# Optimization experiments

Measured on AMD Instinct MI355X. Metric: run time of the kernel, lower is better.

Reference implementation:

```python
"""Hybrid decoder layer (1 layer): parallel head groups (Hymba-style) of a chunked causal
gMLP spatial-gating mixer and an mLSTM matrix-memory mixer, sharing one RMSNorm, one
combined input projection and one output projection, followed by a PEER product-key
expert-retrieval channel mixer and a final RMSNorm.

Inputs:  x (BATCH, SEQ, D_MODEL) float32 plus learned parameters (see setup_inputs).
Output:  (BATCH, SEQ, D_MODEL).
"""
import jax, jax.numpy as jnp
from jax import lax
import numpy as np

D_MODEL = 2048
BATCH = 4
SEQ = 8192
DEPTH = 1

EPS = 1e-6
GM_HEADS = 8
GM_HEAD_DIM = 128
GM_W = GM_HEADS * GM_HEAD_DIM
GM_CHUNK = 128
ML_HEADS = 4
ML_QK_DIM = 128
ML_V_DIM = 256
ML_QK_W = ML_HEADS * ML_QK_DIM
ML_W = ML_HEADS * ML_V_DIM
ML_CHUNK = 128
ML_CONV = 4
MIX_W = GM_W + ML_W
SPLITS = [GM_W, GM_W, ML_QK_W, ML_QK_W, ML_W, ML_W, ML_HEADS, ML_HEADS]
PROJ_W = sum(SPLITS)
PEER_HEADS = 8
PEER_QDIM = 128
PEER_HALF = PEER_QDIM // 2
N_KEYS = 128
N_EXPERTS = N_KEYS * N_KEYS
PEER_TOPK = 16
PEER_TOKENS = 128


def rmsnorm(x, g):
    xf = x.astype(jnp.float32)
    y = xf * lax.rsqrt(jnp.mean(xf * xf, axis=-1, keepdims=True) + EPS)
    return (y * g.astype(jnp.float32)).astype(x.dtype)


def head_rmsnorm(y, g, n_heads):
    shp = y.shape
    yh = y.reshape(shp[:-1] + (n_heads, shp[-1] // n_heads))
    return rmsnorm(yh, g.reshape(n_heads, -1)).reshape(shp)


def causal_depthwise_conv(x, w, b):
    c = x.shape[-1]
    y = lax.conv_general_dilated(x, w[:, None, :].astype(x.dtype), window_strides=(1,),
                                 padding=[(w.shape[0] - 1, 0)],
                                 dimension_numbers=("NWC", "WIO", "NWC"),
                                 feature_group_count=c)
    return y + b.astype(x.dtype)


def mlstm_chunk_step(carry, inp):
    """One chunk of the stabilised chunkwise-parallel mLSTM.
    carry: C (B,H,dk,dv), n (B,H,dk), m (B,H) -- stabilised states (true = exp(m)*state)
    inp: q,k (B,H,L,dk), v (B,H,L,dv), ig, lf (B,H,L) log input / log forget gates."""
    C, n, m = carry
    q, k, v, ig, lf = inp
    L = q.shape[2]
    causal = jnp.tril(jnp.ones((L, L), dtype=bool))
    b = jnp.cumsum(lf, axis=-1)
    dmat = b[..., :, None] - b[..., None, :] + ig[..., None, :]
    dmat = jnp.where(causal, dmat, -jnp.inf)
    inter = b + m[..., None]
    m_t = jnp.maximum(inter, jnp.max(dmat, axis=-1))
    w_intra = jnp.exp(dmat - m_t[..., None])
    a_inter = jnp.exp(inter - m_t)
    s = jnp.einsum("bhtd,bhsd->bhts", q, k) * w_intra
    num = jnp.einsum("bhts,bhsv->bhtv", s, v) + a_inter[..., None] * jnp.einsum("bhtd,bhdv->bhtv", q, C)
    den = jnp.sum(s, axis=-1) + a_inter * jnp.einsum("bhtd,bhd->bht", q, n)
    h = num / jnp.maximum(jnp.abs(den), jnp.exp(-m_t))[..., None]
    b_end = b[..., -1]
    g = b_end[..., None] - b + ig
    m_new = jnp.maximum(b_end + m, jnp.max(g, axis=-1))
    ws = jnp.exp(g - m_new[..., None])
    ac = jnp.exp(b_end + m - m_new)
    C_new = ac[..., None, None] * C + jnp.einsum("bhs,bhsd,bhsv->bhdv", ws, k, v)
    n_new = ac[..., None] * n + jnp.einsum("bhs,bhsd->bhd", ws, k)
    return (C_new, n_new, m_new), h


def setup_inputs(seed: int = 0) -> dict:
    key = jax.random.key(seed)
    ks = jax.random.split(key, 24)
    f32 = jnp.float32
    nrm = lambda k, shp, s: jax.random.normal(k, shp, f32) * s
    gain = lambda k, n: 1.0 + 0.02 * jax.random.normal(k, (n,), f32)
    tri = jnp.tril(jnp.ones((GM_CHUNK, GM_CHUNK), f32))
    return {
        "x": jax.random.normal(ks[0], (BATCH, SEQ, D_MODEL), f32),
        "norm1_g": gain(ks[1], D_MODEL),
        "w_in": nrm(ks[2], (D_MODEL, PROJ_W), D_MODEL ** -0.5),
        "gm_vnorm_g": gain(ks[3], GM_W),
        "w_spatial": nrm(ks[4], (GM_HEADS, GM_CHUNK, GM_CHUNK), 0.5 * GM_CHUNK ** -0.5) * tri,
        "b_spatial": 1.0 + 0.01 * jax.random.normal(ks[5], (GM_HEADS, GM_CHUNK), f32),
        "ml_conv_w": nrm(ks[6], (ML_CONV, 2 * ML_QK_W), ML_CONV ** -0.5),
        "ml_conv_b": nrm(ks[7], (2 * ML_QK_W,), 0.01),
        "ml_b_i": nrm(ks[8], (ML_HEADS,), 0.1),
        "ml_b_f": jnp.linspace(3.0, 6.0, ML_HEADS, dtype=f32) + nrm(ks[9], (ML_HEADS,), 0.1),
        "gm_out_g": gain(ks[10], GM_W),
        "ml_out_g": gain(ks[11], ML_W),
        "w_out": nrm(ks[12], (MIX_W, D_MODEL), MIX_W ** -0.5),
        "norm2_g": gain(ks[13], D_MODEL),
        "peer_wq": nrm(ks[14], (D_MODEL, PEER_HEADS * PEER_QDIM), D_MODEL ** -0.5),
        "peer_k1": nrm(ks[15], (PEER_HEADS, N_KEYS, PEER_HALF), PEER_HALF ** -0.5),
        "peer_k2": nrm(ks[16], (PEER_HEADS, N_KEYS, PEER_HALF), PEER_HALF ** -0.5),
        "peer_u": nrm(ks[17], (N_EXPERTS, D_MODEL), D_MODEL ** -0.5),
        "peer_v": nrm(ks[18], (N_EXPERTS, D_MODEL), (PEER_HEADS * PEER_TOPK) ** -0.5),
        "final_g": gain(ks[19], D_MODEL),
    }


def reference(x, norm1_g, w_in, gm_vnorm_g, w_spatial, b_spatial, ml_conv_w, ml_conv_b,
              ml_b_i, ml_b_f, gm_out_g, ml_out_g, w_out, norm2_g, peer_wq, peer_k1,
              peer_k2, peer_u, peer_v, final_g):
    B, S, D = x.shape
    f32 = jnp.float32
    for _layer in range(DEPTH):
        h = rmsnorm(x, norm1_g)
        proj = h @ w_in.astype(h.dtype)
        idx = np.cumsum(SPLITS)[:-1].tolist()
        p_u, p_v, p_q, p_k, p_mv, p_o, p_i, p_f = jnp.split(proj, idx, axis=-1)

        nc_g = S // GM_CHUNK
        u = jax.nn.gelu(p_u)
        vg = rmsnorm(jax.nn.gelu(p_v), gm_vnorm_g)
        vc = vg.reshape(B, nc_g, GM_CHUNK, GM_HEADS, GM_HEAD_DIM)
        causal = jnp.tril(jnp.ones((GM_CHUNK, GM_CHUNK), dtype=bool))
        ws_m = jnp.where(causal, w_spatial, 0.0).astype(vc.dtype)
        mixed = jnp.einsum("hts,bcshd->bcthd", ws_m, vc) + b_spatial.T.astype(vc.dtype)[None, None, :, :, None]
        y_gm = u * mixed.reshape(B, S, GM_W)

        qk = jax.nn.silu(causal_depthwise_conv(jnp.concatenate([p_q, p_k], axis=-1), ml_conv_w, ml_conv_b))
        q, k = jnp.split(qk.astype(f32), 2, axis=-1)
        q = q.reshape(B, S, ML_HEADS, ML_QK_DIM)
        k = k.reshape(B, S, ML_HEADS, ML_QK_DIM) * (ML_QK_DIM ** -0.5)
        v = p_mv.astype(f32).reshape(B, S, ML_HEADS, ML_V_DIM)
        ig = p_i.astype(f32) + ml_b_i.astype(f32)
        lf = jax.nn.log_sigmoid(p_f.astype(f32) + ml_b_f.astype(f32))
        nc_m = S // ML_CHUNK
        to_c = lambda a: jnp.transpose(a.reshape(B, nc_m, ML_CHUNK, ML_HEADS, a.shape[-1]), (1, 0, 3, 2, 4))
        to_cg = lambda a: jnp.transpose(a.reshape(B, nc_m, ML_CHUNK, ML_HEADS), (1, 0, 3, 2))
        init = (jnp.zeros((B, ML_HEADS, ML_QK_DIM, ML_V_DIM), f32),
                jnp.zeros((B, ML_HEADS, ML_QK_DIM), f32),
                jnp.zeros((B, ML_HEADS), f32))
        _, hs = lax.scan(mlstm_chunk_step, init, (to_c(q), to_c(k), to_c(v), to_cg(ig), to_cg(lf)))
        h_ml = jnp.transpose(hs, (1, 0, 3, 2, 4)).reshape(B, S, ML_W).astype(x.dtype)
        y_ml = jax.nn.sigmoid(p_o) * h_ml

        y_mix = jnp.concatenate([head_rmsnorm(y_gm, gm_out_g, GM_HEADS),
                                 head_rmsnorm(y_ml, ml_out_g, ML_HEADS)], axis=-1)
        x = x + y_mix @ w_out.astype(y_mix.dtype)

        h2 = rmsnorm(x, norm2_g)
        T = B * S
        hb = h2.reshape(T // PEER_TOKENS, PEER_TOKENS, D)

        def peer_block(xc):
            qp = (xc @ peer_wq.astype(xc.dtype)).reshape(PEER_TOKENS, PEER_HEADS, PEER_QDIM)
            q1, q2 = qp[..., :PEER_HALF], qp[..., PEER_HALF:]
            s1 = jnp.einsum("thd,hnd->thn", q1, peer_k1.astype(xc.dtype)).astype(f32)
            s2 = jnp.einsum("thd,hnd->thn", q2, peer_k2.astype(xc.dtype)).astype(f32)
            v1, i1 = lax.top_k(s1, PEER_TOPK)
            v2, i2 = lax.top_k(s2, PEER_TOPK)
            cand_s = (v1[..., :, None] + v2[..., None, :]).reshape(PEER_TOKENS, PEER_HEADS, PEER_TOPK * PEER_TOPK)
            cand_i = (i1[..., :, None] * N_KEYS + i2[..., None, :]).reshape(PEER_TOKENS, PEER_HEADS, PEER_TOPK * PEER_TOPK)
            sv, pos = lax.top_k(cand_s, PEER_TOPK)
            eidx = jnp.take_along_axis(cand_i, pos, axis=-1)
            gate = jax.nn.softmax(sv, axis=-1).astype(xc.dtype)
            u_sel = peer_u.astype(xc.dtype)[eidx]
            v_sel = peer_v.astype(xc.dtype)[eidx]
            act = jax.nn.gelu(jnp.einsum("td,thkd->thk", xc, u_sel))
            return jnp.einsum("thk,thkd->td", gate * act, v_sel)

        y_peer = lax.map(peer_block, hb).reshape(B, S, D)
        x = x + y_peer
    return rmsnorm(x, final_g)
```

## Files before the change

kernel.hip:

```cpp
#include <hip/hip_runtime.h>
#include <hip/hip_cooperative_groups.h>
#include <cstdio>
#include <cstdint>
namespace cg = cooperative_groups;
namespace pg8 {
#define PG8_LAS __attribute__((address_space(3)))
typedef unsigned short bf16_t;
typedef short bf16x8 __attribute__((ext_vector_type(8)));
typedef float f32x4 __attribute__((ext_vector_type(4)));
typedef unsigned u32x4 __attribute__((ext_vector_type(4)));
constexpr int BM = 256, BK = 64, HALF = 128, HTB = HALF * BK * 2  , STAGE_BYTES = 8 * HTB, NXCD = 8, WGM = 8;

__host__ __device__ __forceinline__ int lds_byte(int r, int c) { const int st = (r >> 4) * 2 + (c >> 5), rr = r & 15, cc = c & 31, ob = rr * 64 + cc * 2; return st * 1024 + (ob ^ (((ob >> 9) & 1) << 5)); }
__host__ __device__ __forceinline__ void stage_rc(int b, int& R, int& C) { const int st = b / 1024, sb = b % 1024, swz = sb ^ (((sb >> 9) & 1) << 5); R = (st >> 1) * 16 + swz / 64; C = (st & 1) * 32 + (swz % 64) / 2; }
__host__ __device__ __forceinline__ int perm32(int rho) { const int n = rho >> 4, i = rho & 15; return 8 * (i >> 2) + 4 * n + (i & 3); }

struct Unit { int pm, pn; };
struct Gemm { const bf16_t* A; const bf16_t* Bt; int M, N, K; };

struct StaticOrder {
    int nM, nN, nwg, G, c;
    __host__ __device__ void init(int M, int N, int G_, int c_) { nM = M / BM; nN = N / BM; nwg = nM * nN; G = G_; c = c_; }
    __host__ __device__ bool next(int i, Unit& u) const {
        const long L = (long)i * G + c; if (L >= nwg) return false;
// ... 10 lines not shown
    const int tid = threadIdx.x, wid = __builtin_amdgcn_readfirstlane(tid >> 6), lane = tid & 63, wr = wid >> 2, wc = wid & 3, fr = lane & 15, fq = lane >> 4;
    const int K = g.K, nt = K / BK;
    unsigned voffA[2], voffB[2];
#pragma unroll
    for (int i = 0; i < 2; ++i) { int R, C; stage_rc(tid * 16 + i * 8192, R, C); const int Rb = Epi::PERM ? ((R & ~31) + perm32(R & 31)) : R;
        voffA[i] = (unsigned)(R * K + C) * 2u; voffB[i] = (unsigned)(Rb * K + C) * 2u; }
    const size_t kstep = (size_t)(BK * 2);
    const size_t hstep = (size_t)HALF * K * 2;
    const size_t tstep = 2 * hstep;
    const unsigned ldsw = (unsigned)wid * 1024u;
    const int aoff = lds_byte(wr * 64 + fr, fq * 8), boff = lds_byte(wc * 32 + fr, fq * 8);
#define PG8_SA(b, h) (((b) * 2 + (h)) * HTB)
#define PG8_SB(b, h) ((4 + (b) * 2 + (h)) * HTB)
#define PG8_STAGE(bufoff, gbase, voff) do { _Pragma("unroll") for (int _i = 0; _i < 2; ++_i) \
        __builtin_amdgcn_global_load_lds((const unsigned*)((const char*)(gbase) + (voff)[_i]), (PG8_LAS unsigned*)(lds + (bufoff) + ldsw + _i * 8192), 16, 0, 0); } while (0)
#define PG8_LDA(dst, b, h) do { _Pragma("unroll") for (int m = 0; m < 4; ++m) _Pragma("unroll") for (int k = 0; k < 2; ++k) dst[m][k] = *(const PG8_LAS bf16x8*)(lds + PG8_SA(b, h) + aoff + m * 2048 + k * 1024); } while (0)
#define PG8_LDB(dst, b, h) do { _Pragma("unroll") for (int n = 0; n < 2; ++n) _Pragma("unroll") for (int k = 0; k < 2; ++k) dst[n][k] = *(const PG8_LAS bf16x8*)(lds + PG8_SB(b, h) + boff + n * 2048 + k * 1024); } while (0)
#define PG8_MMA(ai, bj, At, Bt) do { __builtin_amdgcn_s_setprio(1); _Pragma("unroll") for (int m = 0; m < 4; ++m) _Pragma("unroll") for (int n = 0; n < 2; ++n) _Pragma("unroll") for (int k = 0; k < 2; ++k) \
        acc[ai][bj][m][n] = __builtin_amdgcn_mfma_f32_16x16x32_bf16(Bt[n][k], At[m][k], acc[ai][bj][m][n], 0, 0, 0); __builtin_amdgcn_s_setprio(0); } while (0)
#define PG8_WAIT_V(n) asm volatile("s_waitcnt vmcnt(" #n ")" ::: "memory")
#define PG8_WAIT_L(n) asm volatile("s_waitcnt lgkmcnt(" #n ")" ::: "memory")
#define PG8_BAR __builtin_amdgcn_s_barrier()
#define PG8_SCHED __builtin_amdgcn_sched_barrier(0)
    Unit cur, nxt; int ui = 0;
    if (!S.next(0, cur)) return;
    f32x4 acc[2][2][4][2];
#pragma unroll
    for (int a = 0; a < 2; ++a)
#pragma unroll
        for (int b = 0; b < 2; ++b)
#pragma unroll
            for (int m = 0; m < 4; ++m)
#pragma unroll
                for (int n = 0; n < 2; ++n) acc[a][b][m][n] = (f32x4){0.f, 0.f, 0.f, 0.f};
    bf16x8 At[4][2], B0[2][2], B1[2][2];
    const char* cA = (const char*)g.A + (size_t)cur.pm * tstep; const char* cB = (const char*)g.Bt + (size_t)cur.pn * tstep;
    S.a_ready(cur);
    if constexpr (SP2) {
        PG8_STAGE(PG8_SB(0, 0), cB, voffB); PG8_STAGE(PG8_SB(0, 1), cB + hstep, voffB); PG8_STAGE(PG8_SA(0, 0), cA, voffA); PG8_STAGE(PG8_SA(0, 1), cA + hstep, voffA);
        if (wr == 1) PG8_BAR;
        PG8_WAIT_V(2); PG8_BAR;
        PG8_STAGE(PG8_SB(1, 0), cB + kstep, voffB); PG8_STAGE(PG8_SA(1, 0), cA + kstep, voffA); PG8_STAGE(PG8_SB(1, 1), cB + hstep + kstep, voffB);
        PG8_WAIT_V(6); PG8_BAR;
    } else {
        PG8_STAGE(PG8_SB(0, 0), cB, voffB); PG8_STAGE(PG8_SA(0, 0), cA, voffA); PG8_STAGE(PG8_SB(0, 1), cB + hstep, voffB); PG8_STAGE(PG8_SA(0, 1), cA + hstep, voffA);
        if (wr == 1) PG8_BAR;
        PG8_WAIT_V(4); PG8_BAR;
        PG8_STAGE(PG8_SB(1, 0), cB + kstep, voffB); PG8_STAGE(PG8_SA(1, 0), cA + kstep, voffA); PG8_STAGE(PG8_SB(1, 1), cB + hstep + kstep, voffB);
        PG8_WAIT_V(6); PG8_BAR;
    }
    for (;;) {
        const bool has_next = S.next(ui + 1, nxt);
        const char* nA = has_next ? (const char*)g.A + (size_t)nxt.pm * tstep : cA; const char* nB = has_next ? (const char*)g.Bt + (size_t)nxt.pn * tstep : cB;
        for (int t = 0; t < nt; t += 2) {
            const bool last = (t == nt - 2);
            const char* a1 = cA + (size_t)(t + 1) * kstep;
            const char* a2 = last ? nA : cA + (size_t)(t + 2) * kstep; const char* b2 = last ? nB : cB + (size_t)(t + 2) * kstep;
            const char* a3 = a2 + kstep; const char* b3 = b2 + kstep;
            if (last && has_next) S.a_ready(nxt);
            if constexpr (SP2) {
            PG8_LDB(B0, 0, 0); PG8_LDB(B1, 0, 1); PG8_SCHED; PG8_LDA(At, 0, 0); PG8_STAGE(PG8_SA(1, 1), a1 + hstep, voffA);
            PG8_WAIT_V(8); PG8_WAIT_L(0); PG8_BAR; PG8_MMA(0, 0, At, B0); PG8_MMA(0, 1, At, B1); PG8_BAR; PG8_SCHED;
            PG8_LDA(At, 0, 1); PG8_STAGE(PG8_SB(0, 0), b2, voffB); PG8_STAGE(PG8_SB(0, 1), b2 + hstep, voffB); PG8_STAGE(PG8_SA(0, 0), a2, voffA);
            PG8_WAIT_V(8); PG8_WAIT_L(0); PG8_BAR; PG8_MMA(1, 0, At, B0); PG8_MMA(1, 1, At, B1); PG8_BAR; PG8_SCHED;
            PG8_LDB(B0, 1, 0); PG8_LDB(B1, 1, 1); PG8_SCHED; PG8_LDA(At, 1, 0); PG8_STAGE(PG8_SA(0, 1), a2 + hstep, voffA);
            PG8_WAIT_V(8); PG8_WAIT_L(0); PG8_BAR; PG8_MMA(0, 0, At, B0); PG8_MMA(0, 1, At, B1); PG8_BAR; PG8_SCHED;
            PG8_LDA(At, 1, 1); PG8_STAGE(PG8_SB(1, 0), b3, voffB); PG8_STAGE(PG8_SB(1, 1), b3 + hstep, voffB); PG8_STAGE(PG8_SA(1, 0), a3, voffA);
            PG8_WAIT_V(8); PG8_WAIT_L(0); PG8_BAR; PG8_MMA(1, 0, At, B0); PG8_MMA(1, 1, At, B1); PG8_BAR; PG8_SCHED;
            } else {
            PG8_LDB(B0, 0, 0); PG8_SCHED; PG8_LDA(At, 0, 0); PG8_STAGE(PG8_SA(1, 1), a1 + hstep, voffA);
            PG8_WAIT_L(8); PG8_BAR; PG8_WAIT_L(0); PG8_MMA(0, 0, At, B0); PG8_BAR; PG8_SCHED;
            PG8_LDB(B1, 0, 1); PG8_STAGE(PG8_SB(0, 0), b2, voffB);
            PG8_BAR; PG8_WAIT_L(0); PG8_MMA(0, 1, At, B1); PG8_BAR;
            PG8_LDA(At, 0, 1); PG8_STAGE(PG8_SA(0, 0), a2, voffA);
            PG8_BAR; PG8_WAIT_L(0); PG8_MMA(1, 0, At, B0); PG8_BAR; PG8_SCHED;
            PG8_STAGE(PG8_SB(0, 1), b2 + hstep, voffB);
            PG8_WAIT_V(6); PG8_BAR; PG8_MMA(1, 1, At, B1); PG8_BAR;
            PG8_LDB(B0, 1, 0); PG8_SCHED; PG8_LDA(At, 1, 0); PG8_STAGE(PG8_SA(0, 1), a2 + hstep, voffA);
            PG8_WAIT_L(8); PG8_BAR; PG8_WAIT_L(0); PG8_MMA(0, 0, At, B0); PG8_BAR; PG8_SCHED;
            PG8_LDB(B1, 1, 1); PG8_STAGE(PG8_SB(1, 0), b3, voffB);
            PG8_BAR; PG8_WAIT_L(0); PG8_MMA(0, 1, At, B1); PG8_BAR;
            PG8_LDA(At, 1, 1); PG8_STAGE(PG8_SA(1, 0), a3, voffA);
            PG8_BAR; PG8_WAIT_L(0); PG8_MMA(1, 0, At, B0); PG8_BAR; PG8_SCHED;
            PG8_STAGE(PG8_SB(1, 1), b3 + hstep, voffB);
            PG8_WAIT_V(6); PG8_BAR; PG8_MMA(1, 1, At, B1); PG8_BAR;
            }
        }
        if constexpr (ALIGN_EPI) { if (wr == 0) PG8_BAR; }
        if constexpr (!Epi::AFTER_DRAIN) { E(acc, cur, wr, wc, fr, fq); S.done(cur); }
        if (!has_next) break;
#pragma unroll
        for (int a = 0; a < 2; ++a)
#pragma unroll
            for (int b = 0; b < 2; ++b)
#pragma unroll
                for (int m = 0; m < 4; ++m)
#pragma unroll
                    for (int n = 0; n < 2; ++n) acc[a][b][m][n] = (f32x4){0.f, 0.f, 0.f, 0.f};
        cur = nxt; cA = nA; cB = nB; ++ui;
        if constexpr (ALIGN_EPI) { if (wr == 1) PG8_BAR; }
    }
    PG8_WAIT_V(0);
    if constexpr (!ALIGN_EPI) { if (wr == 0) PG8_BAR; }
    PG8_BAR;
    if constexpr (Epi::AFTER_DRAIN) { E.fused(acc, cur, wr, wc, fr, fq, lds, wid, lane); S.done(cur); }
#undef PG8_SA
#undef PG8_SB
#undef PG8_STAGE
#undef PG8_LDA
#undef PG8_LDB
#undef PG8_MMA
#undef PG8_WAIT_V
#undef PG8_WAIT_L
#undef PG8_BAR
#undef PG8_SCHED
}
}

#define LAS __attribute__((address_space(3)))
#define DI __device__ __forceinline__
using pg8::bf16_t; using pg8::bf16x8; using pg8::f32x4; using pg8::u32x4; using pg8::cvt_pk_bf16;
typedef unsigned u32x2 __attribute__((ext_vector_type(2)));
typedef float f32x2 __attribute__((ext_vector_type(2)));

constexpr int T_TOK = 32768, DM = 2048, NPROJ = 5120, PROJW = 5128;
constexpr int NTHREADS = 512;
constexpr int LDS_BYTES = 147456;
constexpr float EPS = 1e-6f;

constexpr size_t WS_XN = 0;
constexpr size_t WS_P = 134217728;
constexpr size_t WS_X1G = WS_P;
constexpr size_t WS_Q = WS_P + 134217728;
constexpr size_t WS_WINT = WS_P + 335544320;
constexpr size_t WS_WOUTT = WS_WINT + 20971520;
constexpr size_t WS_WQT = WS_WOUTT + 8388608;
constexpr size_t WS_UB = WS_WQT + 4194304;
constexpr size_t WS_VB = WS_UB + 67108864;
constexpr size_t WS_ST = WS_VB + 67108864;
constexpr size_t WS_CPT = WS_ST + 142606336;
constexpr size_t WS_QC = WS_CPT + 71303168;
constexpr size_t WS_KC = WS_QC + 33554432;
constexpr size_t WS_IG = WS_KC + 33554432;
constexpr size_t WS_LF = WS_IG + 524288;
constexpr size_t WS_PSSV = WS_LF + 524288;
constexpr size_t WS_PSS2 = WS_PSSV + 2097152;
constexpr size_t WS_BEND = WS_PSS2 + 4194304;
constexpr size_t WS_GMAX = WS_BEND + 4096;
constexpr size_t WS_MPREV = WS_GMAX + 4096;
constexpr size_t WS_SELID = WS_MPREV + 4096;
constexpr size_t WS_SELG = WS_SELID + 16777216;
constexpr size_t WS_KB1 = WS_SELG + 16777216;
constexpr size_t WS_KB2 = WS_KB1 + 131072;
constexpr size_t WS_END = WS_KB2 + 131072;

struct Params {
    const float *x, *norm1_g, *w_in, *gm_vnorm_g, *w_spatial, *b_spatial, *ml_conv_w, *ml_conv_b, *ml_b_i, *ml_b_f, *gm_out_g, *ml_out_g, *w_out, *norm2_g,
        *peer_wq, *peer_k1, *peer_k2, *peer_u, *peer_v, *final_g;
    float* out;
    unsigned char* ws;
};

template <int CB, int H, int W> DI size_t p_off(int t, int h, int d) { return (size_t)T_TOK * CB + ((size_t)((t >> 7) * H + h) * 128 + (t & 127)) * W + d; }
DI float bf2f(unsigned short h) { return __uint_as_float(((unsigned)h) << 16); }
DI float bflo(unsigned w) { return __uint_as_float(w << 16); }
DI float bfhi(unsigned w) { return __uint_as_float(w & 0xffff0000u); }
DI float rcpf_(float x) { return __builtin_amdgcn_rcpf(x); }
DI float sigmoid_(float x) { return rcpf_(1.f + __expf(-x)); }
DI float gelu_t(float x) { const float z = 1.5957691216057308f * (x + 0.044715f * x * x * x); return x * rcpf_(1.f + __expf(-z)); }
DI float wave_sum(float v) {
#pragma unroll
    for (int o = 32; o; o >>= 1) v += __shfl_xor(v, o);
    return v;
}
DI float wave_max(float v) {
#pragma unroll
    for (int o = 32; o; o >>= 1) v = fmaxf(v, __shfl_xor(v, o));
    return v;
}
DI bf16x8 ld_frag_lds(const LAS unsigned char* p) { return *(const LAS bf16x8*)p; }
#define MFMA16(a, b, c) __builtin_amdgcn_mfma_f32_16x16x32_bf16((a), (b), (c), 0, 0, 0)

struct Epi1 {
    static constexpr bool PERM = true, AFTER_DRAIN = false;
    bf16_t* P; float* pssv;
    DI void operator()(const f32x4 (&acc)[2][2][4][2], const pg8::Unit& u, int wr, int wc, int fr, int fq) const {
        const int row0 = u.pm * 256 + wr * 64 + fr, col0 = u.pn * 256 + wc * 32 + 8 * fq;
        const int mode = u.pn < 8 ? 1 : (u.pn >= 16 ? 2 : 0);
        const bool want_ss = (u.pn >= 4 && u.pn < 8);
#pragma unroll
        for (int ai = 0; ai < 2; ++ai)
#pragma unroll
            for (int m = 0; m < 4; ++m) {
                const int row = row0 + ai * 128 + m * 16;
                const int CB = u.pn < 4 ? 0 : (u.pn < 8 ? 1024 : (u.pn < 10 ? 2048 : (u.pn < 12 ? 2560 : (u.pn < 16 ? 3072 : 4096))));
                const int lw = u.pn < 12 ? 7 : 8, H = u.pn < 8 ? 8 : 4;
                float ss = 0.f;
#pragma unroll
                for (int bj = 0; bj < 2; ++bj) {
                    f32x4 v0 = acc[ai][bj][m][0], v1 = acc[ai][bj][m][1];
                    if (mode == 1) {
#pragma unroll
                        for (int j = 0; j < 4; ++j) { v0[j] = gelu_t(v0[j]); v1[j] = gelu_t(v1[j]); ss += v0[j] * v0[j] + v1[j] * v1[j]; }
                    } else if (mode == 2) {
#pragma unroll
                        for (int j = 0; j < 4; ++j) { v0[j] = sigmoid_(v0[j]); v1[j] = sigmoid_(v1[j]); }
                    }
                    u32x4 w; w.x = cvt_pk_bf16(v0[0], v0[1]); w.y = cvt_pk_bf16(v0[2], v0[3]); w.z = cvt_pk_bf16(v1[0], v1[1]); w.w = cvt_pk_bf16(v1[2], v1[3]);
                    {
                        const int cr = col0 + bj * 128 - CB, hh = cr >> lw, d = cr & ((1 << lw) - 1);
                        *(u32x4*)(P + (size_t)T_TOK * CB + (((size_t)((row >> 7) * H + hh) * 128 + (row & 127)) << lw) + d) = w;
                    }
                }
                if (want_ss) {
                    ss += __shfl_xor(ss, 16); ss += __shfl_xor(ss, 32);
                    if (fq == 0) pssv[(size_t)row * 16 + (u.pn - 4) * 4 + wc] = ss;
                }
            }
    }
};

struct Epi2 {
    static constexpr bool PERM = true, AFTER_DRAIN = false;
    const float* x; bf16_t* x1b; float* pss2;
    DI void operator()(const f32x4 (&acc)[2][2][4][2], const pg8::Unit& u, int wr, int wc, int fr, int fq) const {
        const int row0 = u.pm * 256 + wr * 64 + fr, col0 = u.pn * 256 + wc * 32 + 8 * fq;
#pragma unroll
        for (int ai = 0; ai < 2; ++ai)
#pragma unroll
            for (int m = 0; m < 4; ++m) {
                const int row = row0 + ai * 128 + m * 16;
                float ss = 0.f;
#pragma unroll
                for (int bj = 0; bj < 2; ++bj) {
                    const size_t o = (size_t)row * DM + col0 + bj * 128;
                    const f32x4 v0 = acc[ai][bj][m][0] + *(const f32x4*)(x + o), v1 = acc[ai][bj][m][1] + *(const f32x4*)(x + o + 4);
#pragma unroll
                    for (int j = 0; j < 4; ++j) ss += v0[j] * v0[j] + v1[j] * v1[j];
                    u32x4 w; w.x = cvt_pk_bf16(v0[0], v0[1]); w.y = cvt_pk_bf16(v0[2], v0[3]); w.z = cvt_pk_bf16(v1[0], v1[1]); w.w = cvt_pk_bf16(v1[2], v1[3]);
                    *(u32x4*)(x1b + o) = w;
                }
                ss += __shfl_xor(ss, 16); ss += __shfl_xor(ss, 32);
                if (fq == 0) pss2[(size_t)row * 32 + u.pn * 4 + wc] = ss;
            }
    }
};

struct Epi3 {
    static constexpr bool PERM = true, AFTER_DRAIN = false;
    bf16_t* Q; const float* pss2;
    DI void operator()(const f32x4 (&acc)[2][2][4][2], const pg8::Unit& u, int wr, int wc, int fr, int fq) const {
        const int row0 = u.pm * 256 + wr * 64 + fr, col0 = u.pn * 256 + wc * 32 + 8 * fq;
#pragma unroll
        for (int ai = 0; ai < 2; ++ai)
#pragma unroll
            for (int m = 0; m < 4; ++m) {
                const int row = row0 + ai * 128 + m * 16;
                float ss = 0.f;
#pragma unroll
                for (int i = 0; i < 8; ++i) { const f32x4 t = *(const f32x4*)(pss2 + (size_t)row * 32 + i * 4); ss += (t[0] + t[1]) + (t[2] + t[3]); }
                const float rstd = rsqrtf(ss * (1.f / 2048.f) + EPS);
#pragma unroll
                for (int bj = 0; bj < 2; ++bj) {
                    const f32x4 v0 = acc[ai][bj][m][0] * rstd, v1 = acc[ai][bj][m][1] * rstd;
                    u32x4 w; w.x = cvt_pk_bf16(v0[0], v0[1]); w.y = cvt_pk_bf16(v0[2], v0[3]); w.z = cvt_pk_bf16(v1[0], v1[1]); w.w = cvt_pk_bf16(v1[2], v1[3]);
                    *(u32x4*)(Q + (size_t)row * 1024 + col0 + bj * 128) = w;
                }
            }
    }
};

DI void phase0(const Params& p, LAS unsigned char* lds) {
    const int tid = threadIdx.x, lane = tid & 63, wave = tid >> 6;
    bf16_t* XN = (bf16_t*)(p.ws + WS_XN);
    {
        LAS float* scr = (LAS float*)lds + wave * (64 * 65);
        const int gw = blockIdx.x * 8 + wave, nw = gridDim.x * 8;
        for (int it = gw; it < 4096; it += nw) {
            const float* W; bf16_t* WT; int ldw, kt, nt;
            if (it < 2560) { W = p.w_in; WT = (bf16_t*)(p.ws + WS_WINT); ldw = PROJW; kt = it / 80; nt = it % 80; }
            else if (it < 3584) { const int j = it - 2560; W = p.w_out; WT = (bf16_t*)(p.ws + WS_WOUTT); ldw = 2048; kt = j >> 5; nt = j & 31; }
            else { const int j = it - 3584; W = p.peer_wq; WT = (bf16_t*)(p.ws + WS_WQT); ldw = 1024; kt = j >> 4; nt = j & 15; }
            const int k0 = kt * 64, n0 = nt * 64;
#pragma unroll 16
            for (int r = 0; r < 64; ++r) scr[r * 65 + lane] = W[(size_t)(k0 + r) * ldw + n0 + lane] * (it >= 3584 ? p.norm2_g[k0 + r] : 1.f);
            __builtin_amdgcn_fence(__ATOMIC_RELEASE, "wavefront"); __builtin_amdgcn_wave_barrier(); __builtin_amdgcn_fence(__ATOMIC_ACQUIRE, "wavefront");
            const int half = lane >> 5, kk = (lane & 31) * 2;
#pragma unroll 8
            for (int nn = 0; nn < 32; ++nn) {
                const int n = 2 * nn + half; const float a = scr[kk * 65 + n], b = scr[(kk + 1) * 65 + n];
                *(unsigned*)(WT + (size_t)(n0 + n) * 2048 + k0 + kk) = cvt_pk_bf16(a, b);
            }
            __builtin_amdgcn_fence(__ATOMIC_RELEASE, "wavefront"); __builtin_amdgcn_wave_barrier(); __builtin_amdgcn_fence(__ATOMIC_ACQUIRE, "wavefront");
        }
    }
    __syncthreads();
    {
        LAS float* wg = (LAS float*)lds;
        for (int idx = tid; idx < 4096; idx += NTHREADS) {
            const int k = idx >> 1, hf = idx & 1;
            const f32x4 v = *(const f32x4*)(p.w_in + (size_t)k * PROJW + 5120 + hf * 4);
            *(LAS f32x4*)(wg + k * 8 + (k >> 3) * 4 + hf * 4) = v;
        }
        __syncthreads();
        float* IG = (float*)(p.ws + WS_IG); float* LF = (float*)(p.ws + WS_LF);
        for (int row0 = 2 * (blockIdx.x * 8 + wave); row0 < T_TOK; row0 += 2 * gridDim.x * 8) {
            f32x4 xv[2][8];
// ... 431 lines not shown
    int* SELID = (int*)(p.ws + WS_SELID); float* SELG = (float*)(p.ws + WS_SELG);
    unsigned pk = 0u, validmask = 0u;
#pragma unroll
    for (int q = 0; q < 4; ++q) {
        const int target = 4 * c + q; int ci = 0, cj = 0, cnt = 0; bool v = false;
#pragma unroll
        for (int i = 0; i < 16; ++i) { const int nj = 16 / (i + 1); if (target >= cnt && target < cnt + nj) { ci = i; cj = target - cnt; v = true; } cnt += nj; }
        pk |= (unsigned)((ci << 4) | cj) << (8 * q); validmask |= (v ? 1u : 0u) << q;
    }
    for (int tile = blockIdx.x * 8 + wave; tile < T_TOK / 16; tile += gridDim.x * 8) {
        const int tok0 = tile * 16;
        for (int h = 0; h < 8; ++h) {
            bf16x8 a1[2], a2[2];
            {
                const bf16_t* qp = Q + (size_t)(tok0 + c) * 1024 + h * 128 + g * 8;
                a1[0] = *(const bf16x8*)qp; a1[1] = *(const bf16x8*)(qp + 32); a2[0] = *(const bf16x8*)(qp + 64); a2[1] = *(const bf16x8*)(qp + 96);
            }
            f32x4 acc1[8], acc2[8];
#pragma unroll
            for (int nt = 0; nt < 8; ++nt) {
                const size_t ko = ((size_t)(h * 128 + nt * 16 + c)) * 64 + g * 8;
                acc1[nt] = (f32x4){0.f, 0.f, 0.f, 0.f}; acc2[nt] = (f32x4){0.f, 0.f, 0.f, 0.f};
                acc1[nt] = MFMA16(a1[0], *(const bf16x8*)(KB1 + ko), acc1[nt]); acc1[nt] = MFMA16(a1[1], *(const bf16x8*)(KB1 + ko + 32), acc1[nt]);
                acc2[nt] = MFMA16(a2[0], *(const bf16x8*)(KB2 + ko), acc2[nt]); acc2[nt] = MFMA16(a2[1], *(const bf16x8*)(KB2 + ko + 32), acc2[nt]);
            }
#pragma unroll
            for (int r = 0; r < 4; ++r) {
                unsigned s[8];
#pragma unroll
                for (int nt = 0; nt < 8; ++nt) s[nt] = (ord_key(acc1[nt][r]) & ~0x7Fu) | (unsigned)(127 - (nt * 16 + c));
                CEX(s[0], s[1]); CEX(s[2], s[3]); CEX(s[4], s[5]); CEX(s[6], s[7]); CEX(s[0], s[2]); CEX(s[1], s[3]); CEX(s[4], s[6]); CEX(s[5], s[7]); CEX(s[1], s[2]); CEX(s[5], s[6]);
                CEX(s[0], s[4]); CEX(s[1], s[5]); CEX(s[2], s[6]); CEX(s[3], s[7]); CEX(s[2], s[4]); CEX(s[3], s[5]); CEX(s[1], s[2]); CEX(s[3], s[4]); CEX(s[5], s[6]);
                const unsigned list1 = top16_row<8>(s, c);
#pragma unroll
                for (int nt = 0; nt < 8; ++nt) s[nt] = (ord_key(acc2[nt][r]) & ~0x7Fu) | (unsigned)(127 - (nt * 16 + c));
                CEX(s[0], s[1]); CEX(s[2], s[3]); CEX(s[4], s[5]); CEX(s[6], s[7]); CEX(s[0], s[2]); CEX(s[1], s[3]); CEX(s[4], s[6]); CEX(s[5], s[7]); CEX(s[1], s[2]); CEX(s[5], s[6]);
                CEX(s[0], s[4]); CEX(s[1], s[5]); CEX(s[2], s[6]); CEX(s[3], s[7]); CEX(s[2], s[4]); CEX(s[3], s[5]); CEX(s[1], s[2]); CEX(s[3], s[4]); CEX(s[5], s[6]);
                const unsigned list2 = top16_row<8>(s, c);
                unsigned cs[4];
#pragma unroll
                for (int q = 0; q < 4; ++q) {
                    const int ci = (int)((pk >> (8 * q + 4)) & 15u), cj = (int)((pk >> (8 * q)) & 15u);
                    const unsigned k1 = (unsigned)__shfl((int)list1, rowbase + ci), k2 = (unsigned)__shfl((int)list2, rowbase + cj);
                    const float cand = key_val(k1 & ~0x7Fu) + key_val(k2 & ~0x7Fu);
                    cs[q] = ((validmask >> q) & 1u) ? ((ord_key(cand) & ~0x3Fu) | (unsigned)(63 - (4 * c + q))) : 0u;
                }
                CEX(cs[0], cs[1]); CEX(cs[2], cs[3]); CEX(cs[0], cs[2]); CEX(cs[1], cs[3]); CEX(cs[1], cs[2]);
                const unsigned sel = top16_row<4>(cs, c);
                const int slot = 63 - (int)(sel & 63u);
                const unsigned pkv = (unsigned)__shfl((int)pk, rowbase + (slot >> 2));
                const int cij = (int)((pkv >> (8 * (slot & 3))) & 0xFFu);
                const unsigned e1 = (unsigned)__shfl((int)list1, rowbase + (cij >> 4)), e2 = (unsigned)__shfl((int)list2, rowbase + (cij & 15));
                const int eid = (127 - (int)(e1 & 127u)) * 128 + (127 - (int)(e2 & 127u));
                const float sv = key_val(sel & ~0x3Fu), mx = key_val(row_max_u32(sel) & ~0x3Fu);
                const float ev = __expf(sv - mx);
                const float sum = row_sum_f32(ev);
                const size_t o = (size_t)(tok0 + 4 * g + r) * 128 + h * 16 + c;
                SELID[o] = eid; SELG[o] = ev * rcpf_(sum);
            }
        }
    }
}

DI f32x2 pkfma(f32x2 a, f32x2 b, f32x2 c) { return __builtin_elementwise_fma(a, b, c); }
DI void peer_gather(const Params& p, LAS unsigned char* lds) {
    const int tid = threadIdx.x, lane = tid & 63, wave = __builtin_amdgcn_readfirstlane(tid >> 6);
    LAS float* scr = (LAS float*)lds + wave * (16 * 68);
    LAS float* cfl = (LAS float*)(lds + 8 * 16 * 68 * 4) + wave * 128;
    const unsigned char* Ub = p.ws + WS_UB; const unsigned char* Vb = p.ws + WS_VB;
    const float* PSS2 = (const float*)(p.ws + WS_PSS2);
    const int* SELID = (const int*)(p.ws + WS_SELID); const float* SELG = (const float*)(p.ws + WS_SELG);
    const int gw = blockIdx.x * 8 + wave, nw = gridDim.x * 8;
    for (int t = gw; t < T_TOK; t += nw) {
        const int idA = SELID[(size_t)t * 128 + lane], idB = SELID[(size_t)t * 128 + 64 + lane];
        const float gA = SELG[(size_t)t * 128 + lane], gB = SELG[(size_t)t * 128 + 64 + lane];
        const bf16_t* xrow = (const bf16_t*)(p.ws + WS_X1G) + (size_t)t * DM + lane * 32;
        float* orow = p.out + (size_t)t * DM + lane * 32;
        const float pv = lane < 32 ? PSS2[(size_t)t * 32 + lane] : 0.f;
        const float rstd2 = rsqrtf(wave_sum(pv) * (1.f / 2048.f) + EPS);
        f32x2 h2[16];
#pragma unroll
        for (int q = 0; q < 4; ++q) {
            const u32x4 xw = *(const u32x4*)(xrow + q * 8);
            const f32x4 g0 = *(const f32x4*)(p.norm2_g + lane * 32 + q * 8), g1 = *(const f32x4*)(p.norm2_g + lane * 32 + q * 8 + 4);
            h2[4 * q] = (f32x2){bflo(xw.x) * rstd2 * g0[0], bfhi(xw.x) * rstd2 * g0[1]};
            h2[4 * q + 1] = (f32x2){bflo(xw.y) * rstd2 * g0[2], bfhi(xw.y) * rstd2 * g0[3]};
            h2[4 * q + 2] = (f32x2){bflo(xw.z) * rstd2 * g1[0], bfhi(xw.z) * rstd2 * g1[1]};
            h2[4 * q + 3] = (f32x2){bflo(xw.w) * rstd2 * g1[2], bfhi(xw.w) * rstd2 * g1[3]};
        }
        constexpr int NPK = 8;
        u32x4 buf[2][NPK]; unsigned short bsc[2][NPK];
#define PEER_LOAD(TB, st, base) do { const int idv_ = ((base) < 64) ? idA : idB; _Pragma("unroll") for (int e_ = 0; e_ < NPK; ++e_) { \
            const int id_ = __builtin_amdgcn_readlane(idv_, ((base) + e_) & 63); const unsigned char* r_ = (TB) + (size_t)id_ * 1152; \
            buf[st][e_] = *(const u32x4*)(r_ + lane * 16); bsc[st][e_] = *(const unsigned short*)(r_ + 1024 + lane * 2); } } while (0)
#define PEER_DOT(st, slot0) do { _Pragma("unroll") for (int e_ = 0; e_ < NPK; ++e_) { f32x2 a2_ = {0.f, 0.f}; \
            _Pragma("unroll") for (int d_ = 0; d_ < 4; ++d_) { const unsigned w_ = buf[st][e_][d_]; \
                a2_ = pkfma(h2[d_ * 4 + 0], __builtin_amdgcn_cvt_scalef32_pk_f32_fp4(w_, 1.0f, 0), a2_); a2_ = pkfma(h2[d_ * 4 + 1], __builtin_amdgcn_cvt_scalef32_pk_f32_fp4(w_, 1.0f, 1), a2_); \
                a2_ = pkfma(h2[d_ * 4 + 2], __builtin_amdgcn_cvt_scalef32_pk_f32_fp4(w_, 1.0f, 2), a2_); a2_ = pkfma(h2[d_ * 4 + 3], __builtin_amdgcn_cvt_scalef32_pk_f32_fp4(w_, 1.0f, 3), a2_); } \
            scr[((slot0) + e_) * 68 + lane] = (a2_[0] + a2_[1]) * bf2f(bsc[st][e_]); } } while (0)
        PEER_LOAD(Ub, 0, 0);
        for (int b = 0; b < 128 / NPK; b += 2) {
            PEER_LOAD(Ub, 1, (b + 1) * NPK);
            PEER_DOT(0, (b * NPK) & 15);
            if (b + 2 < 128 / NPK) PEER_LOAD(Ub, 0, (b + 2) * NPK);
            PEER_DOT(1, ((b + 1) * NPK) & 15);
            if ((((b + 2) * NPK) & 15) == 0) {
                WAVE_LDS_SYNC();
                float sum = 0.f;
#pragma unroll
                for (int i = 0; i < 4; ++i) { const f32x4 r = *(const LAS f32x4*)(scr + (lane >> 2) * 68 + (lane & 3) * 16 + 4 * i); sum += (r[0] + r[1]) + (r[2] + r[3]); }
                sum += __shfl_xor(sum, 1); sum += __shfl_xor(sum, 2);
                const int k0 = (b + 2) * NPK - 16;
                const int k = k0 + (lane >> 2);
                const float gate = __shfl((k0 < 64) ? gA : gB, k & 63);
                if ((lane & 3) == 0) cfl[k] = gate * gelu_t(sum);
                WAVE_LDS_SYNC();
            }
        }
        f32x2 acc[16];
#pragma unroll
        for (int i = 0; i < 16; ++i) acc[i] = (f32x2){0.f, 0.f};
#define PEER_AXPY(st, base) do { _Pragma("unroll") for (int e_ = 0; e_ < NPK; ++e_) { const float c_ = cfl[(base) + e_] * bf2f(bsc[st][e_]); const f32x2 c2_ = {c_, c_}; \
            _Pragma("unroll") for (int d_ = 0; d_ < 4; ++d_) { const unsigned w_ = buf[st][e_][d_]; \
                acc[d_ * 4 + 0] = pkfma(c2_, __builtin_amdgcn_cvt_scalef32_pk_f32_fp4(w_, 1.0f, 0), acc[d_ * 4 + 0]); acc[d_ * 4 + 1] = pkfma(c2_, __builtin_amdgcn_cvt_scalef32_pk_f32_fp4(w_, 1.0f, 1), acc[d_ * 4 + 1]); \
                acc[d_ * 4 + 2] = pkfma(c2_, __builtin_amdgcn_cvt_scalef32_pk_f32_fp4(w_, 1.0f, 2), acc[d_ * 4 + 2]); acc[d_ * 4 + 3] = pkfma(c2_, __builtin_amdgcn_cvt_scalef32_pk_f32_fp4(w_, 1.0f, 3), acc[d_ * 4 + 3]); } } } while (0)
        PEER_LOAD(Vb, 0, 0);
        for (int b = 0; b < 128 / NPK; b += 2) {
            PEER_LOAD(Vb, 1, (b + 1) * NPK);
            PEER_AXPY(0, b * NPK);
            if (b + 2 < 128 / NPK) PEER_LOAD(Vb, 0, (b + 2) * NPK);
            PEER_AXPY(1, (b + 1) * NPK);
        }
        float ss = 0.f;
#pragma unroll
        for (int q = 0; q < 4; ++q) {
            const u32x4 xw = *(const u32x4*)(xrow + q * 8);
            acc[4 * q] += (f32x2){bflo(xw.x), bfhi(xw.x)}; acc[4 * q + 1] += (f32x2){bflo(xw.y), bfhi(xw.y)};
            acc[4 * q + 2] += (f32x2){bflo(xw.z), bfhi(xw.z)}; acc[4 * q + 3] += (f32x2){bflo(xw.w), bfhi(xw.w)};
#pragma unroll
            for (int i = 0; i < 4; ++i) { const f32x2 a = acc[4 * q + i]; ss += a[0] * a[0] + a[1] * a[1]; }
        }
        const float rstd = rsqrtf(wave_sum(ss) * (1.f / 2048.f) + EPS);
#pragma unroll
        for (int q = 0; q < 8; ++q) {
            const f32x4 g0 = *(const f32x4*)(p.final_g + lane * 32 + q * 4);
            const f32x2 a = acc[2 * q], b = acc[2 * q + 1];
            const f32x4 o0 = {a[0] * rstd * g0[0], a[1] * rstd * g0[1], b[0] * rstd * g0[2], b[1] * rstd * g0[3]};
            *(f32x4*)(orow + q * 4) = o0;
        }
        WAVE_LDS_SYNC();
    }
}

#ifndef PROBE_DUP
#define PROBE_DUP 0
#endif
#define REP(bit) for (int rep_ = 0; rep_ < (((PROBE_DUP) >> (bit)) & 1) + 1; ++rep_)
#define PH1() { pg8::Gemm g{(const bf16_t*)(p.ws + WS_XN), (const bf16_t*)(p.ws + WS_WINT), T_TOK, NPROJ, DM}; pg8::StaticOrder S; S.init(T_TOK, NPROJ, G, bx); Epi1 E{(bf16_t*)(p.ws + WS_P), (float*)(p.ws + WS_PSSV)}; pg8::gemm_phase<Epi1, pg8::StaticOrder, true, true>(lds, g, S, E); grid.sync(); }
#define PH3() { pg8::Gemm g{(const bf16_t*)(p.ws + WS_XN), (const bf16_t*)(p.ws + WS_WOUTT), T_TOK, DM, DM}; pg8::StaticOrder S; S.init(T_TOK, DM, G, bx); Epi2 E{p.x, (bf16_t*)(p.ws + WS_X1G), (float*)(p.ws + WS_PSS2)}; pg8::gemm_phase<Epi2, pg8::StaticOrder, true, true>(lds, g, S, E); grid.sync(); }
#define PH4() { pg8::Gemm g{(const bf16_t*)(p.ws + WS_X1G), (const bf16_t*)(p.ws + WS_WQT), T_TOK, 1024, DM}; pg8::StaticOrder S; S.init(T_TOK, 1024, G, bx); Epi3 E{(bf16_t*)(p.ws + WS_Q), (const float*)(p.ws + WS_PSS2)}; pg8::gemm_phase<Epi3, pg8::StaticOrder, true, true>(lds, g, S, E); grid.sync(); }
__global__ void __launch_bounds__(NTHREADS, 2) hymba_fwd(Params p) {
    extern __shared__ __attribute__((aligned(16))) unsigned char smem[];
    LAS unsigned char* lds = (LAS unsigned char*)smem;
    cg::grid_group grid = cg::this_grid();
    const int G = gridDim.x, bx = blockIdx.x;
    REP(0) { phase0(p, lds); grid.sync(); }
    PH1()
#if (PROBE_DUP >> 1) & 1
    PH1()
#endif
    REP(2) {
        for (int si = bx; si < 256; si += G) {
            const int b = si >> 6, c = si & 63;
            gmlp_bc(p, lds, b, c);
            for (int h = 0; h < 4; ++h) mlstm_local(p, lds, b, c, h);
        }
        grid.sync();
    }
    REP(3) { phase_scan(p); grid.sync(); }
    REP(4) { for (int it = bx; it < 1024; it += G) mlstm_out(p, lds, it >> 8, (it >> 2) & 63, it & 3); grid.sync(); }
    PH3()
#if (PROBE_DUP >> 5) & 1
    PH3()
#endif
    PH4()
#if (PROBE_DUP >> 6) & 1
    PH4()
#endif
    REP(7) { peer_select(p); grid.sync(); }
    peer_gather(p, lds);
}

extern "C" void kernel_launch(void* const* d_in, const int* in_sizes, int n_in, void* d_out, int out_size, void* d_ws, size_t ws_size, hipStream_t stream) {
    static int grid_blocks = 0;
    if (grid_blocks == 0) {
        if (n_in != 20 || ws_size < WS_END) { fprintf(stderr, "kernel_launch: unexpected n_in %d or ws_size %zu (need %zu)\n", n_in, ws_size, (size_t)WS_END); grid_blocks = -1; return; }
        int dev = 0, cus = 0, per_cu = 0;
        hipGetDevice(&dev);
        hipDeviceGetAttribute(&cus, hipDeviceAttributeMultiprocessorCount, dev);
        hipFuncSetAttribute((const void*)hymba_fwd, hipFuncAttributeMaxDynamicSharedMemorySize, LDS_BYTES);
        hipOccupancyMaxActiveBlocksPerMultiprocessor(&per_cu, (const void*)hymba_fwd, NTHREADS, LDS_BYTES);
        if (per_cu < 1) { fprintf(stderr, "kernel_launch: occupancy query says %d blocks per CU\n", per_cu); per_cu = 1; }
        if (per_cu > 1) per_cu = 1;
        grid_blocks = cus * per_cu;
        (void)hipGetLastError();
    }
    if (grid_blocks < 0) return;
    Params p{};
    p.x = (const float*)d_in[0]; p.norm1_g = (const float*)d_in[1]; p.w_in = (const float*)d_in[2]; p.gm_vnorm_g = (const float*)d_in[3];
    p.w_spatial = (const float*)d_in[4]; p.b_spatial = (const float*)d_in[5]; p.ml_conv_w = (const float*)d_in[6]; p.ml_conv_b = (const float*)d_in[7];
    p.ml_b_i = (const float*)d_in[8]; p.ml_b_f = (const float*)d_in[9]; p.gm_out_g = (const float*)d_in[10]; p.ml_out_g = (const float*)d_in[11];
    p.w_out = (const float*)d_in[12]; p.norm2_g = (const float*)d_in[13]; p.peer_wq = (const float*)d_in[14]; p.peer_k1 = (const float*)d_in[15];
    p.peer_k2 = (const float*)d_in[16]; p.peer_u = (const float*)d_in[17]; p.peer_v = (const float*)d_in[18]; p.final_g = (const float*)d_in[19];
    p.out = (float*)d_out; p.ws = (unsigned char*)d_ws;
    void* args[] = {&p};
    hipError_t e = hipLaunchCooperativeKernel((const void*)hymba_fwd, dim3(grid_blocks), dim3(NTHREADS), args, LDS_BYTES, stream);
    if (e != hipSuccess) fprintf(stderr, "cooperative launch failed: %s (grid %d)\n", hipGetErrorString(e), grid_blocks);
}
```

Before: 3.206 ms.

## Replace cooperative grid.sync with hierarchical per-XCD atomic barrier

```diff
diff --git a/kernel.hip b/kernel.hip
--- a/kernel.hip
+++ b/kernel.hip
@@ -186,7 +186,8 @@
 constexpr size_t WS_SELG = WS_SELID + 16777216;
 constexpr size_t WS_KB1 = WS_SELG + 16777216;
 constexpr size_t WS_KB2 = WS_KB1 + 131072;
-constexpr size_t WS_END = WS_KB2 + 131072;
+constexpr size_t WS_BAR = WS_KB2 + 131072;
+constexpr size_t WS_END = WS_BAR + 16384;
 
 struct Params {
     const float *x, *norm1_g, *w_in, *gm_vnorm_g, *w_spatial, *b_spatial, *ml_conv_w, *ml_conv_b, *ml_b_i, *ml_b_f, *gm_out_g, *ml_out_g, *w_out, *norm2_g,
@@ -924,19 +925,93 @@
     }
 }
 
+#define XB_TMO      128
+#define XB_XCNT(j)  (256  + 64 * (j))
+#define XB_XSUB(j)  (1280 + 64 * (j))
+#define XB_XGEN(j)  (2304 + 64 * (j))
+#define XB_TOP      3328
+#define XB_TOPGEN   3392
+#define XCD_BAR_WORDS 3456
+#define XB_SPIN_CAP (1u << 18)
+
+__device__ __forceinline__ unsigned xb_ld(unsigned* p)              { return __hip_atomic_load(p, __ATOMIC_RELAXED, __HIP_MEMORY_SCOPE_AGENT); }
+__device__ __forceinline__ unsigned xb_add(unsigned* p, unsigned v) { return __hip_atomic_fetch_add(p, v, __ATOMIC_RELAXED, __HIP_MEMORY_SCOPE_AGENT); }
+__device__ __forceinline__ unsigned xb_xcc_id() { return (unsigned)__builtin_amdgcn_s_getreg((3 << 11) | 20) & 0xFu; }
+#define XB_SPIN(cond, bar) do { unsigned _sp = 0; while (cond) { __builtin_amdgcn_s_sleep(1); \
+    if ((++_sp & 255u) == 0u) { if (xb_ld(&(bar)[XB_TMO])) break; if (_sp > XB_SPIN_CAP) { atomicAdd(&(bar)[XB_TMO], 1u); break; } } } } while (0)
+
+struct XcdBarrier {
+    unsigned* bar; unsigned x;
+    volatile LAS unsigned* st;
+};
+
+__device__ __forceinline__ XcdBarrier xcd_barrier_post(unsigned* bar, volatile LAS unsigned* st) {
+    XcdBarrier b; b.bar = bar; b.x = xb_xcc_id(); b.st = st;
+    if (threadIdx.x == 0) (void)xb_add(&bar[XB_XCNT(b.x)], 1u);
+    return b;
+}
+__device__ __forceinline__ void xcd_barrier_complete(unsigned* bar, unsigned x, unsigned& nloc, unsigned& nx) {
+    const unsigned G = gridDim.x * gridDim.y * gridDim.z;
+    unsigned sum, cnt, mine, sp = 0u;
+    for (;;) {
+        sum = 0u; cnt = 0u; mine = 0u;
+#pragma unroll
+        for (unsigned j = 0; j < 16; ++j) { const unsigned c = xb_ld(&bar[XB_XCNT(j)]); sum += c; cnt += (c > 0u) ? 1u : 0u; mine = (j == x) ? c : mine; }
+        if (sum == G) break;
+        __builtin_amdgcn_s_sleep(1);
+        if ((++sp & 255u) == 0u) { if (xb_ld(&bar[XB_TMO])) break; if (sp > XB_SPIN_CAP) { atomicAdd(&bar[XB_TMO], 1u); break; } }
+    }
+    nloc = mine > 0u ? mine : 1u; nx = cnt > 0u ? cnt : 1u;
+}
+
+__device__ __forceinline__ void xcd_barrier(const XcdBarrier& b) {
+    asm volatile("s_waitcnt vmcnt(0)" ::: "memory");
+    __syncthreads();
+    if (threadIdx.x == 0) {
+        unsigned* bar = b.bar;
+        __builtin_amdgcn_s_waitcnt(0);
+        unsigned nloc = b.st[0], nx = b.st[1];
+        if (nloc == 0u) { xcd_barrier_complete(bar, b.x, nloc, nx); b.st[0] = nloc; b.st[1] = nx; }
+        const unsigned old = xb_add(&bar[XB_XSUB(b.x)], 1u);
+        const unsigned gen = old / nloc;
+        if (old + 1u == (gen + 1u) * nloc) {
+            __builtin_amdgcn_fence(__ATOMIC_RELEASE, "agent");
+            asm volatile("s_waitcnt vmcnt(0)" ::: "memory");
+            const unsigned og = xb_add(&bar[XB_TOP], 1u);
+            const unsigned tg = og / nx;
+            if (og + 1u == (tg + 1u) * nx) xb_add(&bar[XB_TOPGEN], 1u);
+            else XB_SPIN(xb_ld(&bar[XB_TOPGEN]) == tg, bar);
+            __builtin_amdgcn_fence(__ATOMIC_ACQUIRE, "agent");
+            xb_add(&bar[XB_XGEN(b.x)], 1u);
+            asm volatile("s_waitcnt vmcnt(0)" ::: "memory");
+        } else {
+            XB_SPIN(xb_ld(&bar[XB_XGEN(b.x)]) == gen, bar);
+            __builtin_amdgcn_fence(__ATOMIC_ACQUIRE, "agent");
+            asm volatile("s_waitcnt vmcnt(0)" ::: "memory");
+        }
+    }
+    __syncthreads();
+}
+
 #ifndef PROBE_DUP
 #define PROBE_DUP 0
 #endif
 #define REP(bit) for (int rep_ = 0; rep_ < (((PROBE_DUP) >> (bit)) & 1) + 1; ++rep_)
-#define PH1() { pg8::Gemm g{(const bf16_t*)(p.ws + WS_XN), (const bf16_t*)(p.ws + WS_WINT), T_TOK, NPROJ, DM}; pg8::StaticOrder S; S.init(T_TOK, NPROJ, G, bx); Epi1 E{(bf16_t*)(p.ws + WS_P), (float*)(p.ws + WS_PSSV)}; pg8::gemm_phase<Epi1, pg8::StaticOrder, true, true>(lds, g, S, E); grid.sync(); }
-#define PH3() { pg8::Gemm g{(const bf16_t*)(p.ws + WS_XN), (const bf16_t*)(p.ws + WS_WOUTT), T_TOK, DM, DM}; pg8::StaticOrder S; S.init(T_TOK, DM, G, bx); Epi2 E{p.x, (bf16_t*)(p.ws + WS_X1G), (float*)(p.ws + WS_PSS2)}; pg8::gemm_phase<Epi2, pg8::StaticOrder, true, true>(lds, g, S, E); grid.sync(); }
-#define PH4() { pg8::Gemm g{(const bf16_t*)(p.ws + WS_X1G), (const bf16_t*)(p.ws + WS_WQT), T_TOK, 1024, DM}; pg8::StaticOrder S; S.init(T_TOK, 1024, G, bx); Epi3 E{(bf16_t*)(p.ws + WS_Q), (const float*)(p.ws + WS_PSS2)}; pg8::gemm_phase<Epi3, pg8::StaticOrder, true, true>(lds, g, S, E); grid.sync(); }
+#define PH1() { pg8::Gemm g{(const bf16_t*)(p.ws + WS_XN), (const bf16_t*)(p.ws + WS_WINT), T_TOK, NPROJ, DM}; pg8::StaticOrder S; S.init(T_TOK, NPROJ, G, bx); Epi1 E{(bf16_t*)(p.ws + WS_P), (float*)(p.ws + WS_PSSV)}; pg8::gemm_phase<Epi1, pg8::StaticOrder, true, true>(lds, g, S, E); xcd_barrier(xbar); }
+#define PH3() { pg8::Gemm g{(const bf16_t*)(p.ws + WS_XN), (const bf16_t*)(p.ws + WS_WOUTT), T_TOK, DM, DM}; pg8::StaticOrder S; S.init(T_TOK, DM, G, bx); Epi2 E{p.x, (bf16_t*)(p.ws + WS_X1G), (float*)(p.ws + WS_PSS2)}; pg8::gemm_phase<Epi2, pg8::StaticOrder, true, true>(lds, g, S, E); xcd_barrier(xbar); }
+#define PH4() { pg8::Gemm g{(const bf16_t*)(p.ws + WS_X1G), (const bf16_t*)(p.ws + WS_WQT), T_TOK, 1024, DM}; pg8::StaticOrder S; S.init(T_TOK, 1024, G, bx); Epi3 E{(bf16_t*)(p.ws + WS_Q), (const float*)(p.ws + WS_PSS2)}; pg8::gemm_phase<Epi3, pg8::StaticOrder, true, true>(lds, g, S, E); xcd_barrier(xbar); }
 __global__ void __launch_bounds__(NTHREADS, 2) hymba_fwd(Params p) {
     extern __shared__ __attribute__((aligned(16))) unsigned char smem[];
     LAS unsigned char* lds = (LAS unsigned char*)smem;
     cg::grid_group grid = cg::this_grid();
     const int G = gridDim.x, bx = blockIdx.x;
+    unsigned* barw = (unsigned*)(p.ws + WS_BAR);
+    volatile LAS unsigned* xst = (volatile LAS unsigned*)(lds + LDS_BYTES - 16);
+    if (threadIdx.x < 4) xst[threadIdx.x] = 0u;
+    if (bx == 0) { for (int i = threadIdx.x; i < XCD_BAR_WORDS; i += NTHREADS) barw[i] = 0u; }
+    __syncthreads();
     REP(0) { phase0(p, lds); grid.sync(); }
+    const XcdBarrier xbar = xcd_barrier_post(barw, xst);
     PH1()
 #if (PROBE_DUP >> 1) & 1
     PH1()
@@ -947,10 +1022,10 @@
             gmlp_bc(p, lds, b, c);
             for (int h = 0; h < 4; ++h) mlstm_local(p, lds, b, c, h);
         }
-        grid.sync();
-    }
-    REP(3) { phase_scan(p); grid.sync(); }
-    REP(4) { for (int it = bx; it < 1024; it += G) mlstm_out(p, lds, it >> 8, (it >> 2) & 63, it & 3); grid.sync(); }
+        xcd_barrier(xbar);
+    }
+    REP(3) { phase_scan(p); xcd_barrier(xbar); }
+    REP(4) { for (int it = bx; it < 1024; it += G) mlstm_out(p, lds, it >> 8, (it >> 2) & 63, it & 3); xcd_barrier(xbar); }
     PH3()
 #if (PROBE_DUP >> 5) & 1
     PH3()
@@ -959,7 +1034,7 @@
 #if (PROBE_DUP >> 6) & 1
     PH4()
 #endif
-    REP(7) { peer_select(p); grid.sync(); }
+    REP(7) { peer_select(p); xcd_barrier(xbar); }
     peer_gather(p, lds);
 }
 
```

Result: faster. 3.109 ms (-3.0%).
